# Optimization experiments

Measured on AMD Instinct MI355X. Metric: run time of the kernel, lower is better.

Reference implementation:

```python
import math
import jax, jax.numpy as jnp
from jax import lax

D_MODEL = 1024
BATCH = 16
SEQ = 2048
DEPTH = 2
DEC_BATCH = 8
DEC_SEQ = 2048

HY_WIDTH = D_MODEL // 2
HY_ORDER = 2
FILT_EMB = 33
FILT_BANDS = (FILT_EMB - 1) // 2
FILT_HIDDEN = 64
DECAY_TARGET = 1e-2
FAST_DECAY_PCT = 0.3
SLOW_DECAY_PCT = 1.5
N_DIR = 2
HEAD_DIM = 64
N_Q_HEADS = (D_MODEL // 2) // HEAD_DIM
N_KV_HEADS = 2
GQA_GROUP = N_Q_HEADS // N_KV_HEADS
WINDOW = 128
BLOCK = 128
ROPE_THETA = 10000.0
ATTN_WIDTH = N_Q_HEADS * HEAD_DIM
KV_WIDTH = N_KV_HEADS * HEAD_DIM
HY_COLS = (HY_ORDER + 1) * HY_WIDTH
IN_COLS = HY_COLS + ATTN_WIDTH + 2 * KV_WIDTH + 2 * D_MODEL
SPLITS = (HY_COLS, HY_COLS + ATTN_WIDTH, HY_COLS + ATTN_WIDTH + KV_WIDTH,
          HY_COLS + ATTN_WIDTH + 2 * KV_WIDTH, HY_COLS + ATTN_WIDTH + 2 * KV_WIDTH + D_MODEL)
PEER_HEADS = 8
N_KEYS = 128
N_EXPERTS = N_KEYS * N_KEYS
PEER_TOPK = 16
PEER_QDIM = 256
PEER_HALF = PEER_QDIM // 2
PEER_CHUNK = 128
EPS = 1e-6


def rmsnorm(x, gain):
    x32 = x.astype(jnp.float32)
    y = x32 * lax.rsqrt(jnp.mean(x32 * x32, axis=-1, keepdims=True) + EPS)
    return y.astype(x.dtype) * gain


def rope(x):
    L = x.shape[1]
    inv = ROPE_THETA ** (-jnp.arange(0, HEAD_DIM, 2, dtype=jnp.float32) / HEAD_DIM)
    ang = jnp.arange(L, dtype=jnp.float32)[:, None] * inv[None, :]
    cos = jnp.cos(ang)[None, :, None, :]
    sin = jnp.sin(ang)[None, :, None, :]
    x32 = x.astype(jnp.float32)
    x1, x2 = x32[..., :HEAD_DIM // 2], x32[..., HEAD_DIM // 2:]
    return jnp.concatenate([x1 * cos - x2 * sin, x2 * cos + x1 * sin], axis=-1).astype(x.dtype)


def implicit_filters(L, w1, b1, freq, w2, b2, w3):
    f32 = jnp.float32
    t = jnp.linspace(0.0, 1.0, L, dtype=f32)[:, None]
    w = 2.0 * math.pi * jnp.arange(L, dtype=f32)[:, None] / L
    bands = jnp.linspace(1e-4, FILT_BANDS - 1, FILT_BANDS, dtype=f32)[None, :]
    z = jnp.concatenate([t, jnp.cos(bands * w), -jnp.sin(bands * w)], axis=-1)
    fr = freq.astype(f32)
    a = jnp.sin(fr * (z @ w1.astype(f32) + b1.astype(f32)))
    a = jnp.sin(fr * (a @ w2.astype(f32) + b2.astype(f32)))
    hf = (a @ w3.astype(f32)).reshape(L, HY_ORDER, N_DIR, HY_WIDTH)
    max_decay = math.log(DECAY_TARGET) / FAST_DECAY_PCT
    min_decay = math.log(DECAY_TARGET) / SLOW_DECAY_PCT
    deltas = jnp.linspace(min_decay, max_decay, HY_WIDTH, dtype=f32)
    hf = hf * jnp.exp(-t * jnp.abs(deltas))[:, None, None, :]
    h_full = jnp.concatenate([hf[:, :, 0], jnp.zeros((1, HY_ORDER, HY_WIDTH), f32), hf[:0:-1, :, 1]], axis=0)
    return jnp.fft.rfft(h_full, axis=0)


def fftconv(u, Hf, bias):
    L = u.shape[1]
    u32 = u.astype(jnp.float32)
    U = jnp.fft.rfft(u32, n=2 * L, axis=1)
    y = jnp.fft.irfft(U * Hf[None], n=2 * L, axis=1)[:, :L]
    return (y + u32 * bias.astype(jnp.float32)).astype(u.dtype)


def window_attention(q, k, v, sink):
    B, L = q.shape[0], q.shape[1]
    nb = L // BLOCK
    qb = q.reshape(B, nb, BLOCK, N_KV_HEADS, GQA_GROUP, HEAD_DIM)
    pad = ((0, 0), (BLOCK, BLOCK), (0, 0), (0, 0))
    kp = jnp.pad(k, pad).reshape(B, nb + 2, BLOCK, N_KV_HEADS, HEAD_DIM)
    vp = jnp.pad(v, pad).reshape(B, nb + 2, BLOCK, N_KV_HEADS, HEAD_DIM)
    kb = jnp.concatenate([kp[:, :-2], kp[:, 1:-1], kp[:, 2:]], axis=2)
    vb = jnp.concatenate([vp[:, :-2], vp[:, 1:-1], vp[:, 2:]], axis=2)
    s = jnp.einsum('bnqkgd,bnjkd->bnkgqj', qb, kb).astype(jnp.float32) * (HEAD_DIM ** -0.5)
    blk = jnp.arange(nb)[:, None, None] * BLOCK
    qpos = blk + jnp.arange(BLOCK)[None, :, None]
    kpos = blk - BLOCK + jnp.arange(3 * BLOCK)[None, None, :]
    valid = (jnp.abs(kpos - qpos) <= WINDOW) & (kpos >= 0) & (kpos < L)
    s = jnp.where(valid[None, :, None, None], s, -jnp.inf)
    sk = sink.astype(jnp.float32).reshape(N_KV_HEADS, GQA_GROUP)[None, None, :, :, None, None]
    m = jnp.maximum(jnp.max(s, axis=-1, keepdims=True), sk)
    p = jnp.exp(s - m)
    p = p / (jnp.sum(p, axis=-1, keepdims=True) + jnp.exp(sk - m))
    o = jnp.einsum('bnkgqj,bnjkd->bnqkgd', p.astype(v.dtype), vb)
    return o.reshape(B, L, ATTN_WIDTH)


def token_mixer(h, w_in, conv_w, conv_b, f_w1, f_b1, f_freq, f_w2, f_b2, f_w3, f_bias,
                q_gain, k_gain, sink, w_pa, w_pb, w_out):
    B, L, _ = h.shape
    z = h @ w_in
    hy, q, k, v, ga, gb = jnp.split(z, SPLITS, axis=-1)
    hp = jnp.pad(hy, ((0, 0), (1, 1), (0, 0)))
    hy = hp[:, :-2] * conv_w[0] + hp[:, 1:-1] * conv_w[1] + hp[:, 2:] * conv_w[2] + conv_b
    v0, x1, x2 = jnp.split(hy, HY_ORDER + 1, axis=-1)
    Hf = implicit_filters(L, f_w1, f_b1, f_freq, f_w2, f_b2, f_w3)
    zz = x1 * fftconv(v0, Hf[:, 0], f_bias[0])
    ya = x2 * fftconv(zz, Hf[:, 1], f_bias[1])
    q = rope(rmsnorm(q.reshape(B, L, N_Q_HEADS, HEAD_DIM), q_gain))
    k = rope(rmsnorm(k.reshape(B, L, N_KV_HEADS, HEAD_DIM), k_gain))
    v = v.reshape(B, L, N_KV_HEADS, HEAD_DIM)
    yb = window_attention(q, k, v, sink)
    merged = jax.nn.sigmoid(ga) * (ya @ w_pa) + jax.nn.sigmoid(gb) * (yb @ w_pb)
    return merged @ w_out


def peer(h, wq, k1, k2, u_tab, v_tab):
    B, L, D = h.shape
    T = B * L
    ht = h.reshape(T, D)
    q = (ht @ wq).reshape(T, PEER_HEADS, PEER_QDIM)
    s1 = jnp.einsum('thd,nd->thn', q[..., :PEER_HALF], k1).astype(jnp.float32)
    s2 = jnp.einsum('thd,nd->thn', q[..., PEER_HALF:], k2).astype(jnp.float32)
    v1, i1 = lax.top_k(s1, PEER_TOPK)
    v2, i2 = lax.top_k(s2, PEER_TOPK)
    cand = (v1[..., :, None] + v2[..., None, :]).reshape(T, PEER_HEADS, PEER_TOPK * PEER_TOPK)
    vs, ic = lax.top_k(cand, PEER_TOPK)
    e1 = jnp.take_along_axis(i1, ic // PEER_TOPK, axis=-1)
    e2 = jnp.take_along_axis(i2, ic % PEER_TOPK, axis=-1)
    idx = e1 * N_KEYS + e2
    g = jax.nn.softmax(vs, axis=-1).astype(h.dtype)
    nc = T // PEER_CHUNK

    def chunk(args):
        xc, ec, gc = args
        a = jnp.einsum('td,thkd->thk', xc, u_tab[ec])
        w = gc * jax.nn.gelu(a, approximate=False)
        return jnp.einsum('thk,thkd->td', w, v_tab[ec])

    y = lax.map(chunk, (ht.reshape(nc, PEER_CHUNK, D),
                        idx.reshape(nc, PEER_CHUNK, PEER_HEADS, PEER_TOPK),
                        g.reshape(nc, PEER_CHUNK, PEER_HEADS, PEER_TOPK)))
    return y.reshape(B, L, D)


def trunk(x, c, w_mod, b_mod, g_norm1, g_norm2, w_in, conv_w, conv_b, f_w1, f_b1, f_freq, f_w2, f_b2, f_w3,
          f_bias, q_gain, k_gain, sink, w_pa, w_pb, w_out, peer_wq, peer_k1, peer_k2, peer_u, peer_v):
    for l in range(DEPTH):
        mod = jax.nn.silu(c) @ w_mod[l] + b_mod[l]
        sh1, sc1, gt1, sh2, sc2, gt2 = [m[:, None, :] for m in jnp.split(mod, 6, axis=-1)]
        h = rmsnorm(x, g_norm1[l]) * (1.0 + sc1) + sh1
        x = x + gt1 * token_mixer(h, w_in[l], conv_w[l], conv_b[l], f_w1[l], f_b1[l], f_freq[l], f_w2[l],
                                  f_b2[l], f_w3[l], f_bias[l], q_gain[l], k_gain[l], sink[l],
                                  w_pa[l], w_pb[l], w_out[l])
        h = rmsnorm(x, g_norm2[l]) * (1.0 + sc2) + sh2
        x = x + gt2 * peer(h, peer_wq[l], peer_k1[l], peer_k2[l], peer_u[l], peer_v[l])
    return x


def setup_inputs(seed: int = 0) -> dict:
    key = jax.random.key(seed)
    ks = iter(jax.random.split(key, 32))
    f32 = jnp.float32

    def nrm(shape, scale):
        return jax.random.normal(next(ks), shape, f32) * scale

    def gain(shape):
        return 1.0 + nrm(shape, 0.02)

    D = D_MODEL
    return {
        'x_prompt': nrm((BATCH, SEQ, D), 1.0),
        'x_sample': nrm((DEC_BATCH, DEC_SEQ, D), 1.0),
        'c_prompt': nrm((BATCH, D), 1.0),
        'c_sample': nrm((DEC_BATCH, D), 1.0),
        'w_mod': nrm((DEPTH, D, 6 * D), 0.5 * D ** -0.5),
        'b_mod': nrm((DEPTH, 6 * D), 0.02),
        'g_norm1': gain((DEPTH, D)),
        'g_norm2': gain((DEPTH, D)),
        'w_in': nrm((DEPTH, D, IN_COLS), D ** -0.5),
        'conv_w': nrm((DEPTH, 3, HY_COLS), 3 ** -0.5),
        'conv_b': nrm((DEPTH, HY_COLS), 0.02),
        'f_w1': nrm((DEPTH, FILT_EMB, FILT_HIDDEN), FILT_EMB ** -0.5),
        'f_b1': nrm((DEPTH, FILT_HIDDEN), 0.02),
        'f_freq': gain((DEPTH, FILT_HIDDEN)),
        'f_w2': nrm((DEPTH, FILT_HIDDEN, FILT_HIDDEN), FILT_HIDDEN ** -0.5),
        'f_b2': nrm((DEPTH, FILT_HIDDEN), 0.02),
        'f_w3': nrm((DEPTH, FILT_HIDDEN, HY_ORDER * N_DIR * HY_WIDTH), 0.02),
        'f_bias': nrm((DEPTH, HY_ORDER, HY_WIDTH), 0.5),
        'q_gain': gain((DEPTH, HEAD_DIM)),
        'k_gain': gain((DEPTH, HEAD_DIM)),
        'sink': nrm((DEPTH, N_Q_HEADS), 0.5),
        'w_pa': nrm((DEPTH, HY_WIDTH, D), HY_WIDTH ** -0.5),
        'w_pb': nrm((DEPTH, ATTN_WIDTH, D), ATTN_WIDTH ** -0.5),
        'w_out': nrm((DEPTH, D, D), D ** -0.5),
        'peer_wq': nrm((DEPTH, D, PEER_HEADS * PEER_QDIM), D ** -0.5),
        'peer_k1': nrm((DEPTH, N_KEYS, PEER_HALF), PEER_HALF ** -0.5),
        'peer_k2': nrm((DEPTH, N_KEYS, PEER_HALF), PEER_HALF ** -0.5),
        'peer_u': nrm((DEPTH, N_EXPERTS, D), D ** -0.5),
        'peer_v': nrm((DEPTH, N_EXPERTS, D), PEER_HEADS ** -0.5),
    }


def reference(x_prompt, x_sample, c_prompt, c_sample, w_mod, b_mod, g_norm1, g_norm2, w_in, conv_w, conv_b,
              f_w1, f_b1, f_freq, f_w2, f_b2, f_w3, f_bias, q_gain, k_gain, sink, w_pa, w_pb, w_out,
              peer_wq, peer_k1, peer_k2, peer_u, peer_v):
    y_prompt = trunk(x_prompt, c_prompt, w_mod, b_mod, g_norm1, g_norm2, w_in, conv_w, conv_b, f_w1, f_b1,
                     f_freq, f_w2, f_b2, f_w3, f_bias, q_gain, k_gain, sink, w_pa, w_pb, w_out,
                     peer_wq, peer_k1, peer_k2, peer_u, peer_v)
    y_sample = trunk(x_sample, c_sample, w_mod, b_mod, g_norm1, g_norm2, w_in, conv_w, conv_b, f_w1, f_b1,
                     f_freq, f_w2, f_b2, f_w3, f_bias, q_gain, k_gain, sink, w_pa, w_pb, w_out,
                     peer_wq, peer_k1, peer_k2, peer_u, peer_v)
    return (y_prompt, y_sample)
```

## Files before the change

kernel.hip:

```cpp
#include <hip/hip_runtime.h>
#include <hip/hip_bf16.h>
#include <hip/hip_cooperative_groups.h>
#include <cstdio>
#include <cstdint>
namespace cg = cooperative_groups;

typedef unsigned short bf16_t;
using bf16x8 = __attribute__((ext_vector_type(8))) short;
using f32x16 = __attribute__((ext_vector_type(16))) float;

constexpr int DM = 1024;
constexpr int NB = 24;
constexpr int SEQ = 2048;
constexpr int NTOK = NB * SEQ;
constexpr int NBP = 16;
constexpr int INC = 4352;
constexpr int HYC = 1536;
constexpr int HYW = 512;
constexpr int QKVC = 768;
constexpr int TM = 192;
constexpr int NTILE = NTOK / TM;
constexpr int NTHR = 512;
constexpr int NEXP = 16384;
constexpr int SMEM_BYTES = 155648;
// ... 1097 lines not shown
        for (int i = 0; i < 16; ++i) xch[ttok * 17 + i] = key[i];
      }
    }
    __syncthreads();
    if (tid < TM) {
      {
        float g[16];
#pragma unroll
        for (int i = 0; i < 16; ++i) g[i] = xch[tid * 17 + i];
        merge16_desc(key, g);
      }
      if ((ch & 1) == 0) {
#pragma unroll
        for (int i = 0; i < 16; ++i) v1k[i] = key[i];
      } else {
#pragma unroll
        for (int i = 0; i < 16; ++i) v2k[i] = key[i];
        float top[16], grp[16];
        {
          constexpr int CI[64] = {0,0,0,0,0,0,0,0,0,0,0,0,0,0,0,0, 1,1,1,1,1,1,1,1, 2,2,2,2,2, 3,3,3,3, 4,4,4, 5,5, 6,6, 7,7, 8,9,10,11,12,13,14,15, 0,0,0,0,0,0,0,0,0,0,0,0,0,0};
          constexpr int CJ[64] = {0,1,2,3,4,5,6,7,8,9,10,11,12,13,14,15, 0,1,2,3,4,5,6,7, 0,1,2,3,4, 0,1,2,3, 0,1,2, 0,1, 0,1, 0,1, 0,0,0,0,0,0,0,0, 0,0,0,0,0,0,0,0,0,0,0,0,0,0};
#pragma unroll
          for (int gq = 0; gq < 4; ++gq) {
#pragma unroll
            for (int i = 0; i < 16; ++i) {
              const int c = gq * 16 + i;
              if (c < 50) {
                const float sv = v1k[CI[c]] + v2k[CJ[c]];
                grp[i] = __uint_as_float((__float_as_uint(sv) & 0xFFFFFF00u) | (unsigned)(CI[c] * 16 + CJ[c]));
              } else grp[i] = -INFINITY;
            }
            sort16_desc(grp);
            if (gq == 0) {
#pragma unroll
              for (int i = 0; i < 16; ++i) top[i] = grp[i];
            } else merge16_desc(top, grp);
          }
        }
        const float mx = top[0];
        float ex[16], sum = 0.f;
#pragma unroll
        for (int k = 0; k < 16; ++k) { ex[k] = __expf(top[k] - mx); sum += ex[k]; }
        const float inv = 1.f / sum;
        const int hh = ch >> 1;
        const size_t ob = ((size_t)(tok0 + tid) * 8 + hh) * 16;
        unsigned char* ltab = (unsigned char*)(smem + 114688) + tid * 32;
#pragma unroll
        for (int q = 0; q < 4; ++q) {
          unsigned w1 = 0, w2 = 0;
#pragma unroll
          for (int b4 = 0; b4 < 4; ++b4) {
            w1 |= (__float_as_uint(v1k[4 * q + b4]) & 0x7Fu) << (8 * b4);
            w2 |= (__float_as_uint(v2k[4 * q + b4]) & 0x7Fu) << (8 * b4);
          }
          *(unsigned*)(ltab + 4 * q) = w1;
          *(unsigned*)(ltab + 16 + 4 * q) = w2;
        }
        unsigned ee[16];
#pragma unroll
        for (int k = 0; k < 16; ++k) {
          const unsigned code = __float_as_uint(top[k]) & 0xFFu;
          ee[k] = (unsigned)ltab[code >> 4] * 128u + (unsigned)ltab[16 + (code & 15u)];
        }
        uint4 i0, i1;
        i0.x = ee[0] | (ee[1] << 16); i0.y = ee[2] | (ee[3] << 16); i0.z = ee[4] | (ee[5] << 16); i0.w = ee[6] | (ee[7] << 16);
        i1.x = ee[8] | (ee[9] << 16); i1.y = ee[10] | (ee[11] << 16); i1.z = ee[12] | (ee[13] << 16); i1.w = ee[14] | (ee[15] << 16);
        *(uint4*)(p.pidx + ob) = i0; *(uint4*)(p.pidx + ob + 8) = i1;
#pragma unroll
        for (int q = 0; q < 4; ++q)
          *(float4*)(p.pg + ob + 4 * q) = make_float4(ex[4 * q] * inv, ex[4 * q + 1] * inv, ex[4 * q + 2] * inv, ex[4 * q + 3] * inv);
      }
    }
    __syncthreads();
  }
}

__device__ __forceinline__ unsigned xcc_id() { return (unsigned)__builtin_amdgcn_s_getreg((3 << 11) | 20) & 7u; }
__device__ __forceinline__ bool next_slice_item(unsigned* cnt, int& x, int& j, int& tries, char* smem, int tid) {
  int* sh = (int*)(smem + 8192);
  while (tries < 8) {
    __syncthreads();
    if (tid == 0) *sh = (int)atomicAdd(cnt + x, 1u);
    __syncthreads();
    j = *sh;
    if (j < I_NJ) return true;
    x = (x + 1) & 7; ++tries;
  }
  return false;
}
__device__ __forceinline__ float dpp_xor1(float v) { return __builtin_bit_cast(float, __builtin_amdgcn_update_dpp(0, __builtin_bit_cast(int, v), 0xB1, 0xF, 0xF, true)); }
__device__ __forceinline__ float dpp_xor2(float v) { return __builtin_bit_cast(float, __builtin_amdgcn_update_dpp(0, __builtin_bit_cast(int, v), 0x4E, 0xF, 0xF, true)); }
__device__ __forceinline__ float dpp_hmirror(float v) { return __builtin_bit_cast(float, __builtin_amdgcn_update_dpp(0, __builtin_bit_cast(int, v), 0x141, 0xF, 0xF, true)); }
__device__ __forceinline__ float dpp_ror8(float v) { return __builtin_bit_cast(float, __builtin_amdgcn_update_dpp(0, __builtin_bit_cast(int, v), 0x128, 0xF, 0xF, true)); }

struct I1Ctx { uint4 h0, h1, e0, e1; };
__device__ __forceinline__ void i1_load_ctx(const Params& p, int tok, int x, int g, int ch, I1Ctx& c) {
  const bf16_t* hr = p.hbuf + (size_t)tok * DM + x * 128 + ch * 16;
  c.h0 = *(const uint4*)hr; c.h1 = *(const uint4*)(hr + 8);
  const uint4* pi = (const uint4*)(p.pidx + (size_t)tok * 128 + g * 16);
  c.e0 = pi[0]; c.e1 = pi[1];
}
__device__ __forceinline__ void peer_issue_rows(const unsigned char* Tslice, unsigned lane_off, const uint4& e0, const uint4& e1, uint4 (&rows)[16]) {
  const unsigned ew[8] = {e0.x, e0.y, e0.z, e0.w, e1.x, e1.y, e1.z, e1.w};
#pragma unroll
  for (int rd = 0; rd < 16; ++rd) {
    const unsigned e = (ew[rd >> 1] >> (16 * (rd & 1))) & 0x3FFFu;
    rows[rd] = *(const uint4*)(Tslice + (e * 128u + lane_off));
  }
}
typedef _Float16 f16x2 __attribute__((ext_vector_type(2)));
__device__ __forceinline__ f16x2 bf2_to_h2(unsigned u) {
  f16x2 r; r[0] = (_Float16)lo2f(u); r[1] = (_Float16)hi2f(u); return r;
}
__device__ __forceinline__ void i1_compute(const I1Ctx& c, const uint4 (&rows)[16], bf16_t* dst, int ch) {
  f16x2 hs[8];
  hs[0] = bf2_to_h2(c.h0.x); hs[1] = bf2_to_h2(c.h0.y); hs[2] = bf2_to_h2(c.h0.z); hs[3] = bf2_to_h2(c.h0.w);
  hs[4] = bf2_to_h2(c.h1.x); hs[5] = bf2_to_h2(c.h1.y); hs[6] = bf2_to_h2(c.h1.z); hs[7] = bf2_to_h2(c.h1.w);
  float res[16];
#pragma unroll
  for (int rd = 0; rd < 16; ++rd) {
    const unsigned wd[4] = {rows[rd].x, rows[rd].y, rows[rd].z, rows[rd].w};
    float d0 = 0.f, d1 = 0.f;
#pragma unroll
    for (int q = 0; q < 4; ++q) {
      d0 = __builtin_amdgcn_fdot2(__builtin_amdgcn_cvt_scalef32_pk_f16_fp8((int)wd[q], 1.0f, false), hs[2 * q], d0, false);
      d1 = __builtin_amdgcn_fdot2(__builtin_amdgcn_cvt_scalef32_pk_f16_fp8((int)wd[q], 1.0f, true), hs[2 * q + 1], d1, false);
    }
    float d = d0 + d1;
    d += dpp_xor1(d); d += dpp_xor2(d); d += dpp_hmirror(d);
    res[rd] = d;
  }
  if (ch == 0) {
    uint4 o0, o1;
    o0.x = pack2(res[0], res[1]); o0.y = pack2(res[2], res[3]); o0.z = pack2(res[4], res[5]); o0.w = pack2(res[6], res[7]);
    o1.x = pack2(res[8], res[9]); o1.y = pack2(res[10], res[11]); o1.z = pack2(res[12], res[13]); o1.w = pack2(res[14], res[15]);
    *(uint4*)dst = o0; *(uint4*)(dst + 8) = o1;
  }
}

__device__ void phase_i1(const Params& p, int pass, char* smem) {
  const int tid = otid();
  const int lane = tid & 63, w = tid >> 6;
  const int g = lane >> 3, ch = lane & 7;
  int x = (int)xcc_id(), j = 0, tries = 0;
  while (next_slice_item(p.wq + pass * 8, x, j, tries, smem, tid)) {
    const unsigned char* Ux = p.tabU8 + (size_t)x * NEXP * 128;
    const unsigned loff = ch * 16;
    bf16_t* ap = p.apart + (size_t)x * NTOK * 128 + g * 16;
    const int tokb = j * I_TOK + w;
    I1Ctx c0, c1, c2;
    uint4 rowsA[16], rowsB[16];
    i1_load_ctx(p, tokb, x, g, ch, c0);
    i1_load_ctx(p, tokb + 8, x, g, ch, c1);
    i1_load_ctx(p, tokb + 16, x, g, ch, c2);
    peer_issue_rows(Ux, loff, c0.e0, c0.e1, rowsA);
#pragma unroll 1
    for (int i = 0; i < I_TW; i += 2) {
      I1Ctx c3, c4;
      peer_issue_rows(Ux, loff, c1.e0, c1.e1, rowsB);
      i1_load_ctx(p, tokb + 8 * min(i + 3, I_TW - 1), x, g, ch, c3);
      i1_compute(c0, rowsA, ap + (size_t)(tokb + 8 * i) * 128, ch);
      peer_issue_rows(Ux, loff, c2.e0, c2.e1, rowsA);
      i1_load_ctx(p, tokb + 8 * min(i + 4, I_TW - 1), x, g, ch, c4);
      i1_compute(c1, rowsB, ap + (size_t)(tokb + 8 * (i + 1)) * 128, ch);
      c0 = c2; c1 = c3; c2 = c4;
    }
  }
}

__device__ void phase_w(const Params& p) {
  const int tid = otid();
  const size_t npair8 = (size_t)NTOK * 128 / 8;
  for (size_t q8 = (size_t)blockIdx.x * NTHR + tid; q8 < npair8; q8 += (size_t)gridDim.x * NTHR) {
    const size_t q = q8 * 8;
    float a[8];
#pragma unroll
    for (int i = 0; i < 8; ++i) a[i] = 0.f;
#pragma unroll
    for (int xx = 0; xx < 8; ++xx) {
      const uint4 v = *(const uint4*)(p.apart + (size_t)xx * NTOK * 128 + q);
      a[0] += lo2f(v.x); a[1] += hi2f(v.x); a[2] += lo2f(v.y); a[3] += hi2f(v.y);
      a[4] += lo2f(v.z); a[5] += hi2f(v.z); a[6] += lo2f(v.w); a[7] += hi2f(v.w);
    }
    const float4 g0 = *(const float4*)(p.pg + q), g1 = *(const float4*)(p.pg + q + 4);
    const uint4 ev = *(const uint4*)(p.pidx + q);
    const unsigned ew[4] = {ev.x, ev.y, ev.z, ev.w};
    float su[8], sg[8];
    const float gg[8] = {g0.x, g0.y, g0.z, g0.w, g1.x, g1.y, g1.z, g1.w};
#pragma unroll
    for (int i = 0; i < 8; ++i) {
      const unsigned e = (ew[i >> 1] >> (16 * (i & 1))) & 0x3FFFu;
      su[i] = p.sclU[e];
      sg[i] = gg[i] * p.sclV[e];
    }
    float wv[8];
#pragma unroll
    for (int i = 0; i < 8; ++i) {
      const float av = a[i] * su[i];
      wv[i] = sg[i] * 0.5f * av * (1.f + erff(av * 0.70710678118654752f));
    }
    uint4 o; o.x = pack2(wv[0], wv[1]); o.y = pack2(wv[2], wv[3]); o.z = pack2(wv[4], wv[5]); o.w = pack2(wv[6], wv[7]);
    *(uint4*)(p.wbuf + q) = o;
  }
}

struct I2Ctx { uint4 e0, e1; };
struct I2XG { uint4 w0, w1; float2 xv, gt; };
__device__ __forceinline__ void i2_load_ctx(const Params& p, int tok, int l, int x, int g, int ch, I2Ctx& c) {
  const unsigned off = (unsigned)tok * 256u + (unsigned)g * 32u;
  const uint4* pi = (const uint4*)((const char*)p.pidx + off);
  c.e0 = pi[0]; c.e1 = pi[1];
}
__device__ __forceinline__ void i2_load_xg(const Params& p, int tok, int l, int x, int g, int ch, I2XG& c) {
  const unsigned off = (unsigned)tok * 256u + (unsigned)g * 32u;
  const uint4* pw = (const uint4*)((const char*)p.wbuf + off);
  c.w0 = pw[0]; c.w1 = pw[1];
  const unsigned col = (unsigned)(x * 128 + ch * 16 + 2 * g);
  c.xv = *(const float2*)((const char*)p.out + ((unsigned)tok * 4096u + col * 4u));
  c.gt = *(const float2*)((const char*)p.mod + ((unsigned)(l * NB + (tok >> 11)) * 24576u + 20480u + col * 4u));
}
__device__ __forceinline__ void i2_compute(const Params& p, const I2XG& xg, const uint4 (&rows)[16], int tok, int x, int g, int ch) {
  const unsigned ww[8] = {xg.w0.x, xg.w0.y, xg.w0.z, xg.w0.w, xg.w1.x, xg.w1.y, xg.w1.z, xg.w1.w};
  f32x2 acc[8];
#pragma unroll
  for (int i = 0; i < 8; ++i) acc[i] = f32x2{0.f, 0.f};
#pragma unroll
  for (int rd = 0; rd < 16; ++rd) {
    const unsigned wd[4] = {rows[rd].x, rows[rd].y, rows[rd].z, rows[rd].w};
    const float wsc = (rd & 1) ? hi2f(ww[rd >> 1]) : lo2f(ww[rd >> 1]);
    const f32x2 sw = {wsc, wsc};
#pragma unroll
    for (int q = 0; q < 4; ++q) {
      acc[2 * q] += sw * __builtin_amdgcn_cvt_pk_f32_fp8((int)wd[q], false);
      acc[2 * q + 1] += sw * __builtin_amdgcn_cvt_pk_f32_fp8((int)wd[q], true);
    }
  }
  float r[16];
#pragma unroll
  for (int i = 0; i < 8; ++i) { r[2 * i] = acc[i][0]; r[2 * i + 1] = acc[i][1]; }
  const bool b2 = (g & 4) != 0, b1 = (g & 2) != 0, b0 = (g & 1) != 0;
  float r8[8];
#pragma unroll
  for (int i = 0; i < 8; ++i) {
    const float snd = b2 ? r[i] : r[i + 8];
    const float kp = b2 ? r[i + 8] : r[i];
    r8[i] = kp + __shfl_xor(snd, 32, 64);
  }
  float r4[4];
#pragma unroll
  for (int i = 0; i < 4; ++i) {
    const float snd = b1 ? r8[i] : r8[i + 4];
    const float kp = b1 ? r8[i + 4] : r8[i];
    r4[i] = kp + __shfl_xor(snd, 16, 64);
  }
  float r2[2];
#pragma unroll
  for (int i = 0; i < 2; ++i) {
    const float snd = b0 ? r4[i] : r4[i + 2];
    const float kp = b0 ? r4[i + 2] : r4[i];
    r2[i] = kp + dpp_ror8(snd);
  }
  float2 o;
  o.x = xg.xv.x + xg.gt.x * r2[0];
  o.y = xg.xv.y + xg.gt.y * r2[1];
  *(float2*)((char*)p.out + ((unsigned)tok * 4096u + (unsigned)(x * 128 + ch * 16 + 2 * g) * 4u)) = o;
}

__device__ void phase_i2(const Params& p, int l, int pass, char* smem) {
  const int tid = otid();
  const int lane = tid & 63, w = tid >> 6;
  const int g = lane >> 3, ch = lane & 7;
  int x = (int)xcc_id(), j = 0, tries = 0;
  while (next_slice_item(p.wq + pass * 8, x, j, tries, smem, tid)) {
    const unsigned char* Vx = p.tabV8 + (size_t)x * NEXP * 128;
    const unsigned loff = ch * 16;
    const int tokb = j * I_TOK + w;
    I2Ctx c0, c1;
    I2XG xa, xb;
    uint4 rowsA[16], rowsB[16];
    i2_load_ctx(p, tokb, l, x, g, ch, c0);
    i2_load_ctx(p, tokb + 8, l, x, g, ch, c1);
    peer_issue_rows(Vx, loff, c0.e0, c0.e1, rowsA);
    i2_load_xg(p, tokb, l, x, g, ch, xa);
    i2_load_ctx(p, tokb + 8 * min(2, I_TW - 1), l, x, g, ch, c0);
#pragma unroll 1
    for (int i = 0; i < I_TW; i += 2) {
      __builtin_amdgcn_sched_barrier(0);
      peer_issue_rows(Vx, loff, c1.e0, c1.e1, rowsB);
      i2_load_xg(p, tokb + 8 * (i + 1), l, x, g, ch, xb);
      i2_load_ctx(p, tokb + 8 * min(i + 3, I_TW - 1), l, x, g, ch, c1);
      __builtin_amdgcn_sched_barrier(0);
      i2_compute(p, xa, rowsA, tokb + 8 * i, x, g, ch);
      __builtin_amdgcn_sched_barrier(0);
      peer_issue_rows(Vx, loff, c0.e0, c0.e1, rowsA);
      i2_load_xg(p, tokb + 8 * min(i + 2, I_TW - 1), l, x, g, ch, xa);
      i2_load_ctx(p, tokb + 8 * min(i + 4, I_TW - 1), l, x, g, ch, c0);
      __builtin_amdgcn_sched_barrier(0);
      i2_compute(p, xb, rowsB, tokb + 8 * (i + 1), x, g, ch);
      __builtin_amdgcn_sched_barrier(0);
    }
  }
}

__device__ __forceinline__ void grid_bar(unsigned* cnt, unsigned& epoch) {
  ++epoch;
  const unsigned target = epoch * gridDim.x;
  __syncthreads();
  if (threadIdx.x == 0) {
    __builtin_amdgcn_fence(__ATOMIC_RELEASE, "agent");
    asm volatile("s_waitcnt vmcnt(0)" ::: "memory");
    __hip_atomic_fetch_add(cnt, 1u, __ATOMIC_RELAXED, __HIP_MEMORY_SCOPE_AGENT);
    while (__hip_atomic_load(cnt, __ATOMIC_RELAXED, __HIP_MEMORY_SCOPE_AGENT) < target) __builtin_amdgcn_s_sleep(1);
    __builtin_amdgcn_fence(__ATOMIC_ACQUIRE, "agent");
    asm volatile("s_waitcnt vmcnt(0)" ::: "memory");
  }
  __syncthreads();
}

__global__ void __launch_bounds__(NTHR) mega_kernel(Params p) {
  extern __shared__ __attribute__((aligned(16))) char smem[];
  cg::grid_group grid = cg::this_grid();
  unsigned epoch = 0;
  phase_p0(p, smem);
  grid.sync();
  for (int l = 0; l < 2; ++l) {
    for (int tile = blockIdx.x; tile < NTILE; tile += gridDim.x) phase_c(p, tile, l, l == 0, smem);
    grid_bar(p.wq + 64, epoch);
    phase_de(p, l, smem);
    grid_bar(p.wq + 64, epoch);
    for (int tile = blockIdx.x; tile < NTILE; tile += gridDim.x) {
      phase_f(p, tile, l, l == 0, smem);
      phase_g(p, tile, l, smem);
    }
    grid_bar(p.wq + 64, epoch);
    phase_i1(p, 2 * l, smem);
    grid_bar(p.wq + 64, epoch);
    phase_w(p);
    grid_bar(p.wq + 64, epoch);
    phase_i2(p, l, 2 * l + 1, smem);
    if (l == 0) grid_bar(p.wq + 64, epoch);
  }
}

extern "C" void kernel_launch(void* const* d_in, const int* in_sizes, int n_in, void* d_out, int out_size, void* d_ws,
                              size_t ws_size, hipStream_t stream) {
  Params p{};
  const float* const* in = (const float* const*)d_in;
  p.x_prompt = in[0]; p.x_sample = in[1]; p.c_prompt = in[2]; p.c_sample = in[3]; p.w_mod = in[4]; p.b_mod = in[5];
  p.g1 = in[6]; p.g2 = in[7]; p.w_in = in[8]; p.conv_w = in[9]; p.conv_b = in[10]; p.f_w1 = in[11]; p.f_b1 = in[12];
  p.f_freq = in[13]; p.f_w2 = in[14]; p.f_b2 = in[15]; p.f_w3 = in[16]; p.f_bias = in[17]; p.q_gain = in[18];
  p.k_gain = in[19]; p.sink = in[20]; p.w_pa = in[21]; p.w_pb = in[22]; p.w_out = in[23]; p.peer_wq = in[24];
  p.peer_k1 = in[25]; p.peer_k2 = in[26]; p.peer_u = in[27]; p.peer_v = in[28];
  p.out = (float*)d_out;
  char* ws = (char*)d_ws;
  size_t off = 0;
  auto carve = [&](size_t bytes) { char* r = ws + off; off += (bytes + 255) & ~(size_t)255; return r; };
  p.WinT = (bf16_t*)carve((size_t)2 * INC * DM * 2);
  p.WpaT = (bf16_t*)carve((size_t)2 * DM * HYW * 2);
  p.WpbT = (bf16_t*)carve((size_t)2 * DM * HYW * 2);
  p.WoutT = (bf16_t*)carve((size_t)2 * DM * DM * 2);
  p.WcT = (bf16_t*)carve((size_t)2 * 2048 * DM * 2);
  p.Gf = (bf16_t*)carve((size_t)2 * 2 * 512 * 4096 * 2);
  p.mod = (float*)carve((size_t)2 * NB * 6144 * 4);
  p.rope = (float*)carve((size_t)SEQ * 64 * 4);
  p.tabU8 = (unsigned char*)carve((size_t)NEXP * DM);
  p.tabV8 = (unsigned char*)carve((size_t)NEXP * DM);
  p.sclU = (float*)carve((size_t)NEXP * 4);
  p.sclV = (float*)carve((size_t)NEXP * 4);
  p.wq = (unsigned*)carve(1024);
  p.zT = (bf16_t*)carve((size_t)NB * HYC * SEQ * 2);
  p.yaT = (bf16_t*)carve((size_t)NTOK * HYW * 2);
  p.yb = (bf16_t*)carve((size_t)NTOK * HYW * 2);
  p.zqkv = (bf16_t*)carve((size_t)NTOK * QKVC * 2);
  p.hbuf = (bf16_t*)carve((size_t)NTOK * DM * 2);
  p.merged = p.zT;
  p.yatok = p.zT + (size_t)NTOK * DM;
  p.apart = p.zT;
  p.pidx = (unsigned short*)p.zqkv;
  p.pg = (float*)(p.zqkv + (size_t)NTOK * 128);
  p.pgu = p.pg + (size_t)NTOK * 128;
  p.wbuf = (bf16_t*)(p.pgu + (size_t)NTOK * 128);
  if (off > ws_size) fprintf(stderr, "workspace too small: need %zu have %zu\n", off, ws_size);

  static int grid_blocks = 0;
  if (!grid_blocks) {
    int dev = 0, cus = 0, per_cu = 0;
    hipGetDevice(&dev);
    hipDeviceGetAttribute(&cus, hipDeviceAttributeMultiprocessorCount, dev);
    hipFuncSetAttribute((const void*)mega_kernel, hipFuncAttributeMaxDynamicSharedMemorySize, SMEM_BYTES);
    hipOccupancyMaxActiveBlocksPerMultiprocessor(&per_cu, mega_kernel, NTHR, SMEM_BYTES);
    if (per_cu < 1) per_cu = 1;
    grid_blocks = cus * 1;
    if (grid_blocks > NTILE) grid_blocks = NTILE;
  }
  hipMemsetAsync(p.wq, 0, 1024, stream);
  void* args[] = {&p};
  hipError_t e = hipLaunchCooperativeKernel((const void*)mega_kernel, dim3(grid_blocks), dim3(NTHR), args, SMEM_BYTES, stream);
  if (e != hipSuccess) fprintf(stderr, "cooperative launch failed: %s (grid %d)\n", hipGetErrorString(e), grid_blocks);
}
```

Before: 6.167 ms.

## Replace flat grid barrier with hierarchical per-XCC two-level barrier

```diff
diff --git a/kernel.hip b/kernel.hip
--- a/kernel.hip
+++ b/kernel.hip
@@ -1423,15 +1423,28 @@
   }
 }
 
-__device__ __forceinline__ void grid_bar(unsigned* cnt, unsigned& epoch) {
-  ++epoch;
-  const unsigned target = epoch * gridDim.x;
+constexpr int XB_XCNT = 256, XB_XSUB = 1024, XB_TOP = 2048, XB_GEN = 2112;
+struct XBar { unsigned* w; unsigned xcc, nb, nx, epoch; };
+__device__ __forceinline__ void xbar_setup(XBar& xb, unsigned* w) {
+  xb.w = w; xb.xcc = xcc_id(); xb.epoch = 0;
+  xb.nb = __hip_atomic_load(w + XB_XCNT + 64 * xb.xcc, __ATOMIC_RELAXED, __HIP_MEMORY_SCOPE_AGENT);
+  unsigned nx = 0;
+#pragma unroll
+  for (int j = 0; j < 8; ++j) nx += (__hip_atomic_load(w + XB_XCNT + 64 * j, __ATOMIC_RELAXED, __HIP_MEMORY_SCOPE_AGENT) != 0u) ? 1u : 0u;
+  xb.nx = nx;
+}
+__device__ __forceinline__ void grid_bar(XBar& xb) {
+  ++xb.epoch;
   __syncthreads();
   if (threadIdx.x == 0) {
-    __builtin_amdgcn_fence(__ATOMIC_RELEASE, "agent");
-    asm volatile("s_waitcnt vmcnt(0)" ::: "memory");
-    __hip_atomic_fetch_add(cnt, 1u, __ATOMIC_RELAXED, __HIP_MEMORY_SCOPE_AGENT);
-    while (__hip_atomic_load(cnt, __ATOMIC_RELAXED, __HIP_MEMORY_SCOPE_AGENT) < target) __builtin_amdgcn_s_sleep(1);
+    const unsigned old = __hip_atomic_fetch_add(xb.w + XB_XSUB + 64 * xb.xcc, 1u, __ATOMIC_RELAXED, __HIP_MEMORY_SCOPE_AGENT);
+    if (old + 1u == xb.epoch * xb.nb) {
+      __builtin_amdgcn_fence(__ATOMIC_RELEASE, "agent");
+      asm volatile("s_waitcnt vmcnt(0)" ::: "memory");
+      const unsigned old2 = __hip_atomic_fetch_add(xb.w + XB_TOP, 1u, __ATOMIC_RELAXED, __HIP_MEMORY_SCOPE_AGENT);
+      if (old2 + 1u == xb.epoch * xb.nx) __hip_atomic_store(xb.w + XB_GEN, xb.epoch, __ATOMIC_RELAXED, __HIP_MEMORY_SCOPE_AGENT);
+    }
+    while (__hip_atomic_load(xb.w + XB_GEN, __ATOMIC_RELAXED, __HIP_MEMORY_SCOPE_AGENT) < xb.epoch) __builtin_amdgcn_s_sleep(1);
     __builtin_amdgcn_fence(__ATOMIC_ACQUIRE, "agent");
     asm volatile("s_waitcnt vmcnt(0)" ::: "memory");
   }
@@ -1441,25 +1454,27 @@
 __global__ void __launch_bounds__(NTHR) mega_kernel(Params p) {
   extern __shared__ __attribute__((aligned(16))) char smem[];
   cg::grid_group grid = cg::this_grid();
-  unsigned epoch = 0;
+  if (threadIdx.x == 0) __hip_atomic_fetch_add(p.wq + XB_XCNT + 64 * xcc_id(), 1u, __ATOMIC_RELAXED, __HIP_MEMORY_SCOPE_AGENT);
   phase_p0(p, smem);
   grid.sync();
+  XBar xb;
+  xbar_setup(xb, p.wq);
   for (int l = 0; l < 2; ++l) {
     for (int tile = blockIdx.x; tile < NTILE; tile += gridDim.x) phase_c(p, tile, l, l == 0, smem);
-    grid_bar(p.wq + 64, epoch);
+    grid_bar(xb);
     phase_de(p, l, smem);
-    grid_bar(p.wq + 64, epoch);
+    grid_bar(xb);
     for (int tile = blockIdx.x; tile < NTILE; tile += gridDim.x) {
       phase_f(p, tile, l, l == 0, smem);
       phase_g(p, tile, l, smem);
     }
-    grid_bar(p.wq + 64, epoch);
+    grid_bar(xb);
     phase_i1(p, 2 * l, smem);
-    grid_bar(p.wq + 64, epoch);
+    grid_bar(xb);
     phase_w(p);
-    grid_bar(p.wq + 64, epoch);
+    grid_bar(xb);
     phase_i2(p, l, 2 * l + 1, smem);
-    if (l == 0) grid_bar(p.wq + 64, epoch);
+    if (l == 0) grid_bar(xb);
   }
 }
 
@@ -1488,7 +1503,7 @@
   p.tabV8 = (unsigned char*)carve((size_t)NEXP * DM);
   p.sclU = (float*)carve((size_t)NEXP * 4);
   p.sclV = (float*)carve((size_t)NEXP * 4);
-  p.wq = (unsigned*)carve(1024);
+  p.wq = (unsigned*)carve(16384);
   p.zT = (bf16_t*)carve((size_t)NB * HYC * SEQ * 2);
   p.yaT = (bf16_t*)carve((size_t)NTOK * HYW * 2);
   p.yb = (bf16_t*)carve((size_t)NTOK * HYW * 2);
@@ -1514,7 +1529,7 @@
     grid_blocks = cus * 1;
     if (grid_blocks > NTILE) grid_blocks = NTILE;
   }
-  hipMemsetAsync(p.wq, 0, 1024, stream);
+  hipMemsetAsync(p.wq, 0, 16384, stream);
   void* args[] = {&p};
   hipError_t e = hipLaunchCooperativeKernel((const void*)mega_kernel, dim3(grid_blocks), dim3(NTHR), args, SMEM_BYTES, stream);
   if (e != hipSuccess) fprintf(stderr, "cooperative launch failed: %s (grid %d)\n", hipGetErrorString(e), grid_blocks);
```

Result: no change. 6.125 ms (-0.7%).
